# Performance work log

Hardware: AMD Instinct MI355X
Metric: run time of the kernel (lower is better)

## Reference

```python
import jax, jax.numpy as jnp
from jax import lax
import numpy as np

D_MODEL = 2048
BATCH = 4
SEQ = 2048
DEPTH = 2

GRID_W = 64
CTX_LEN = 256
HEAD_DIM = 128
NA_HEADS = 6
MLA_HEADS = 5
RET_HEADS = 5
NA_WIDTH = NA_HEADS * HEAD_DIM
MLA_WIDTH = MLA_HEADS * HEAD_DIM
RET_WIDTH = RET_HEADS * HEAD_DIM
MIX_WIDTH = NA_WIDTH + MLA_WIDTH + RET_WIDTH
NA_WIN_R = 8
NA_WIN_C = 16
NA_QB = 16
NA_BAND = 2 * NA_WIN_C
MLA_Q_RANK = 512
MLA_KV_RANK = 512
MLA_NOPE = 128
MLA_ROPE = 64
MLA_V = 128
RET_CHUNK = 128
RET_DK = HEAD_DIM
D_FF = 5632
CONV_W = 3
ROPE_BASE = 10000.0
Q_BLOCK = 128
LN_EPS = 1e-5
RMS_EPS = 1e-6
NEG_INF = -1e30
DEEPNORM_ALPHA = (2 * DEPTH) ** 0.25
DEEPNORM_BETA = (8 * DEPTH) ** -0.25
IN_SPLITS = (NA_WIDTH, NA_WIDTH, NA_WIDTH, MLA_Q_RANK, MLA_KV_RANK, MLA_ROPE, RET_WIDTH, RET_WIDTH, RET_WIDTH, RET_WIDTH)
IN_WIDTH = sum(IN_SPLITS)


def layer_norm(x, g, b):
    xf = x.astype(jnp.float32)
    mu = xf.mean(-1, keepdims=True)
    var = jnp.square(xf - mu).mean(-1, keepdims=True)
    return ((xf - mu) * lax.rsqrt(var + LN_EPS) * g + b).astype(x.dtype)


def rms_norm(x, g):
    xf = x.astype(jnp.float32)
    return (xf * lax.rsqrt(jnp.square(xf).mean(-1, keepdims=True) + RMS_EPS) * g).astype(x.dtype)


def head_norm(x):
    xf = x.astype(jnp.float32)
    mu = xf.mean(-1, keepdims=True)
    var = jnp.square(xf - mu).mean(-1, keepdims=True)
    return ((xf - mu) * lax.rsqrt(var + LN_EPS)).astype(x.dtype)


def modulate(x, shift, scale):
    return x * (1.0 + scale) + shift


def split_heads(a, h):
    return a.reshape(a.shape[:-1] + (h, a.shape[-1] // h))


def split_cols(p):
    return jnp.split(p, [int(i) for i in np.cumsum(IN_SPLITS)[:-1]], axis=-1)


def axial_rope_tables(T, rot_dim):
    t = jnp.arange(T)
    row = (t // GRID_W).astype(jnp.float32)
    col = (t % GRID_W).astype(jnp.float32)
    nf = rot_dim // 4
    inv = ROPE_BASE ** (-jnp.arange(nf, dtype=jnp.float32) / nf)
    ar = row[:, None] * inv[None]
    ac = col[:, None] * inv[None]
    ang = jnp.concatenate([ar, ar, ac, ac], -1)
    return jnp.cos(ang), jnp.sin(ang)


def apply_rope(x, cos, sin):
    shape = (x.shape[1],) + (1,) * (x.ndim - 3) + (x.shape[-1],)
    cos = cos.reshape(shape)
    sin = sin.reshape(shape)
    half = x.shape[-1] // 2
    nf = half // 2

    def rot_half(y):
        return jnp.concatenate([-y[..., nf:], y[..., :nf]], -1)

    x_rot = jnp.concatenate([rot_half(x[..., :half]), rot_half(x[..., half:])], -1)
    return (x * cos + x_rot * sin).astype(x.dtype)


def dense_attention(q, k, v):
    B, Tq, H, dk = q.shape
    nb = Tq // Q_BLOCK
    scale = dk ** -0.5
    qb = q.reshape(B, nb, Q_BLOCK, H, dk).transpose(1, 0, 2, 3, 4)

    def block(q_blk):
        s = jnp.einsum('bqhd,bkhd->bhqk', q_blk, k).astype(jnp.float32) * scale
        p = jax.nn.softmax(s, axis=-1).astype(v.dtype)
        return jnp.einsum('bhqk,bkhd->bqhd', p, v)

    out = lax.map(block, qb)
    return out.transpose(1, 0, 2, 3, 4).reshape(B, Tq, H, v.shape[-1])


def neighborhood_attention(q, k, v, kc, vc, rpb):
    B, T, H, d = q.shape
    rows = T // GRID_W
    kr = min(NA_WIN_R, rows)
    ncb = GRID_W // NA_QB
    scale = d ** -0.5
    q_col = np.arange(GRID_W).reshape(ncb, NA_QB)
    col_start = np.clip(q_col - NA_WIN_C // 2, 0, GRID_W - NA_WIN_C)
    band_start = np.minimum(col_start[:, 0], GRID_W - NA_BAND)
    key_col = band_start[:, None] + np.arange(NA_BAND)[None]
    in_win = (key_col[:, None, :] >= col_start[..., None]) & (key_col[:, None, :] < col_start[..., None] + NA_WIN_C)
    dc_idx = np.clip(key_col[:, None, :] - q_col[..., None] + NA_WIN_C - 1, 0, 2 * NA_WIN_C - 2)
    mask = in_win[:, :, None, :]
    kg = k.reshape(B, rows, GRID_W, H, d)
    vg = v.reshape(B, rows, GRID_W, H, d)
    qg = q.reshape(B, rows, ncb, NA_QB, H, d).transpose(1, 0, 2, 3, 4, 5)
    n_loc = kr * NA_BAND

    def row_block(args):
        r, q_r = args
        r0 = jnp.clip(r - kr // 2, 0, rows - kr)
        k_r = lax.dynamic_slice_in_dim(kg, r0, kr, axis=1)[:, :, key_col]
        v_r = lax.dynamic_slice_in_dim(vg, r0, kr, axis=1)[:, :, key_col]
        dr_idx = r0 + jnp.arange(kr) - r + NA_WIN_R - 1
        bias = rpb[:, dr_idx[None, None, :, None], dc_idx[:, :, None, :]]
        s_loc = jnp.einsum('bjqhd,bkjchd->bhjqkc', q_r, k_r).astype(jnp.float32) * scale + bias.astype(jnp.float32)
        s_loc = jnp.where(mask, s_loc, NEG_INF)
        s_ctx = jnp.einsum('bjqhd,bnhd->bhjqn', q_r, kc).astype(jnp.float32) * scale
        s = jnp.concatenate([s_loc.reshape(B, H, ncb, NA_QB, n_loc), s_ctx], -1)
        p = jax.nn.softmax(s, axis=-1).astype(v.dtype)
        p_loc = p[..., :n_loc].reshape(B, H, ncb, NA_QB, kr, NA_BAND)
        out = jnp.einsum('bhjqkc,bkjchd->bjqhd', p_loc, v_r) + jnp.einsum('bhjqn,bnhd->bjqhd', p[..., n_loc:], vc)
        return out.reshape(B, GRID_W, H, d)

    out = lax.map(row_block, (jnp.arange(rows), qg))
    return out.transpose(1, 0, 2, 3, 4).reshape(B, T, H, d)


def mla_q(cq, g_q, w_uq, rope):
    q = split_heads(rms_norm(cq, g_q) @ w_uq, MLA_HEADS)
    q_nope, q_pe = q[..., :MLA_NOPE], q[..., MLA_NOPE:]
    if rope is not None:
        q_pe = apply_rope(q_pe, *rope)
    return jnp.concatenate([q_nope, q_pe], -1)


def mla_kv(ckv, kpe, g_kv, w_ukv, rope):
    kv = split_heads(rms_norm(ckv, g_kv) @ w_ukv, MLA_HEADS)
    k_nope, v = kv[..., :MLA_NOPE], kv[..., MLA_NOPE:]
    if rope is not None:
        kpe = apply_rope(kpe, *rope)
    kpe = jnp.broadcast_to(kpe[:, :, None, :], k_nope.shape[:-1] + (MLA_ROPE,))
    return jnp.concatenate([k_nope, kpe], -1), v


def retention_chunked(q, k, v, log_gamma, s0):
    B, T, H, _ = q.shape
    dv = v.shape[-1]
    L = RET_CHUNK
    n = T // L

    def chunks(a):
        return a.astype(jnp.float32).reshape(B, n, L, H, a.shape[-1]).transpose(1, 0, 3, 2, 4)

    pos = jnp.arange(L, dtype=jnp.float32)
    diff = pos[:, None] - pos[None, :]
    decay = jnp.where(diff >= 0, jnp.exp(jnp.maximum(diff, 0.0)[None] * log_gamma[:, None, None]), 0.0)
    q_dec = jnp.exp((pos + 1.0)[None] * log_gamma[:, None])[:, :, None]
    k_dec = jnp.exp((L - 1.0 - pos)[None] * log_gamma[:, None])[:, :, None]
    chunk_dec = jnp.exp(L * log_gamma)[:, None, None]

    def step(state, qkv):
        qi, ki, vi = qkv
        inner = jnp.einsum('bhlm,bhme->bhle', jnp.einsum('bhld,bhmd->bhlm', qi, ki) * decay, vi)
        cross = jnp.einsum('bhld,bhde->bhle', qi * q_dec, state)
        state = chunk_dec * state + jnp.einsum('bhld,bhle->bhde', ki * k_dec, vi)
        return state, inner + cross

    _, out = lax.scan(step, s0.astype(jnp.float32), (chunks(q), chunks(k), chunks(v)))
    return out.transpose(1, 0, 3, 2, 4).reshape(B, T, H, dv).astype(v.dtype)


def retention_final_state(k, v, log_gamma, reverse):
    C = k.shape[1]
    pos = jnp.arange(C, dtype=jnp.float32)
    steps = pos if reverse else (C - 1.0 - pos)
    w = jnp.exp(steps[None, :] * log_gamma[:, None])
    return jnp.einsum('bmhd,bmhe,hm->bhde', k.astype(jnp.float32), v.astype(jnp.float32), w)


def bidir_retention(q, k, v, lg_f, lg_b, s_f, s_b):
    flip = lambda a: jnp.flip(a, axis=1)
    o_f = retention_chunked(q, k, v, lg_f, s_f)
    o_b = flip(retention_chunked(flip(q), flip(k), flip(v), lg_b, s_b))
    return o_f + o_b


def conv_glu(h, w_up, conv_w, conv_b, w_down):
    T = h.shape[1]
    a, u = jnp.split(h @ w_up, 2, axis=-1)
    pad = CONV_W // 2
    ap = jnp.pad(a, ((0, 0), (pad, pad), (0, 0)))
    acc = conv_b
    for i in range(CONV_W):
        acc = acc + ap[:, i:i + T] * conv_w[i]
    return (jax.nn.silu(acc) * u) @ w_down


def setup_inputs(seed: int = 0) -> dict:
    key = jax.random.key(seed)
    ks = jax.random.split(key, 24)
    f32 = jnp.float32
    D = D_MODEL

    def normal(k, shape, scale):
        return jax.random.normal(k, shape, f32) * scale

    return {
        "x": normal(ks[0], (BATCH, SEQ, D), 1.0),
        "c": normal(ks[1], (BATCH, D), 1.0),
        "ctx": normal(ks[2], (BATCH, CTX_LEN, D), 1.0),
        "c_ctx": normal(ks[3], (D,), 1.0),
        "w_ada": normal(ks[4], (DEPTH, D, 6 * D), 0.5 * D ** -0.5),
        "b_ada": normal(ks[5], (DEPTH, 6 * D), 0.02),
        "w_in": normal(ks[6], (DEPTH, D, IN_WIDTH), D ** -0.5),
        "mla_q_norm": 1.0 + normal(ks[7], (DEPTH, MLA_Q_RANK), 0.02),
        "mla_kv_norm": 1.0 + normal(ks[8], (DEPTH, MLA_KV_RANK), 0.02),
        "w_uq": normal(ks[9], (DEPTH, MLA_Q_RANK, MLA_HEADS * (MLA_NOPE + MLA_ROPE)), MLA_Q_RANK ** -0.5),
        "w_ukv": normal(ks[10], (DEPTH, MLA_KV_RANK, MLA_HEADS * (MLA_NOPE + MLA_V)), MLA_KV_RANK ** -0.5),
        "na_rpb": normal(ks[11], (DEPTH, NA_HEADS, 2 * NA_WIN_R - 1, 2 * NA_WIN_C - 1), 0.02),
        "ret_decay": -5.0 - jnp.arange(RET_HEADS, dtype=f32) + normal(ks[12], (DEPTH, 2, RET_HEADS), 0.1),
        "w_o": normal(ks[13], (DEPTH, MIX_WIDTH, D), DEEPNORM_BETA * MIX_WIDTH ** -0.5),
        "ln1_g": 1.0 + normal(ks[14], (DEPTH, D), 0.02),
        "ln1_b": normal(ks[15], (DEPTH, D), 0.02),
        "w_up": normal(ks[16], (DEPTH, D, 2 * D_FF), D ** -0.5),
        "conv_w": normal(ks[17], (DEPTH, CONV_W, D_FF), CONV_W ** -0.5),
        "conv_b": normal(ks[18], (DEPTH, D_FF), 0.02),
        "w_down": normal(ks[19], (DEPTH, D_FF, D), DEEPNORM_BETA * D_FF ** -0.5),
        "ln2_g": 1.0 + normal(ks[20], (DEPTH, D), 0.02),
        "ln2_b": normal(ks[21], (DEPTH, D), 0.02),
    }


def reference(x, c, ctx, c_ctx, w_ada, b_ada, w_in, mla_q_norm, mla_kv_norm, w_uq, w_ukv, na_rpb, ret_decay,
              w_o, ln1_g, ln1_b, w_up, conv_w, conv_b, w_down, ln2_g, ln2_b):
    B, T, _ = x.shape
    rope_pe = axial_rope_tables(T, MLA_ROPE)
    rope_ret = axial_rope_tables(T, RET_DK)
    silu_c = jax.nn.silu(c)
    silu_cc = jax.nn.silu(c_ctx)
    ret_scale = RET_DK ** -0.5
# ... rest of the reference not shown
```

## Files before the change

kernel.hip:

```cpp
#include <hip/hip_runtime.h>
#include <hip/hip_cooperative_groups.h>
#include <cstdio>
namespace cg = cooperative_groups;

#define LAS __attribute__((address_space(3)))
#define DI __device__ __forceinline__
typedef unsigned short bf16_t;
typedef short bf16x8 __attribute__((ext_vector_type(8)));
typedef float f32x4 __attribute__((ext_vector_type(4)));
typedef float f32x2 __attribute__((ext_vector_type(2)));
typedef unsigned u32x2 __attribute__((ext_vector_type(2)));
typedef unsigned u32x4 __attribute__((ext_vector_type(4)));

constexpr int DM = 2048, TL = 2048, CL = 256, RB = 2304, MR = 9216;
constexpr int INW = 5952, INP = 6144, DFF = 5632;
constexpr int C_NAQ = 0, C_NAK = 768, C_NAV = 1536, C_CQ = 2304, C_CKV = 2816, C_KPE = 3328, C_RQ = 3392, C_RK = 4032, C_RV = 4672, C_RG = 5312;
constexpr float ALPHA = 1.4142135623730951f;

constexpr size_t al(size_t x) { return (x + 255) & ~(size_t)255; }
constexpr size_t WS_CTL = 0;
constexpr size_t CTL_BYTES = 32768;
constexpr size_t WS_QCTR = 16384;
constexpr size_t WS_MOD = CTL_BYTES;
constexpr size_t WS_TABM = al(WS_MOD + 2ull * 5 * 12288 * 4);
// ... 154 lines not shown
#define G_LDA(dst, b, h) do { _Pragma("unroll") for (int m = 0; m < 4; ++m) _Pragma("unroll") for (int k = 0; k < 2; ++k) dst[m][k] = *(const LAS bf16x8*)(lds + G_SA(b, h) + aoff + m * 2048 + k * 1024); } while (0)
#define G_LDB(dst, b, h) do { _Pragma("unroll") for (int n = 0; n < 2; ++n) _Pragma("unroll") for (int k = 0; k < 2; ++k) dst[n][k] = *(const LAS bf16x8*)(lds + G_SB(b, h) + boff + n * 2048 + k * 1024); } while (0)
#define G_MMA(ai, bj, At, Bt_) do { __builtin_amdgcn_s_setprio(1); _Pragma("unroll") for (int m = 0; m < 4; ++m) _Pragma("unroll") for (int n = 0; n < 2; ++n) _Pragma("unroll") for (int k = 0; k < 2; ++k) \
        acc[ai][bj][m][n] = __builtin_amdgcn_mfma_f32_16x16x32_bf16(Bt_[n][k], At[m][k], acc[ai][bj][m][n], 0, 0, 0); __builtin_amdgcn_s_setprio(0); } while (0)
#define G_WAIT_V(n) asm volatile("s_waitcnt vmcnt(" #n ")" ::: "memory")
#define G_WAIT_L(n) asm volatile("s_waitcnt lgkmcnt(" #n ")" ::: "memory")
#define G_BAR __builtin_amdgcn_s_barrier()
#define G_SCHED __builtin_amdgcn_sched_barrier(0)
    Unit cur, nxt; int ui = 0;
    if (!S.next(0, cur)) return;
    f32x4 acc[2][2][4][2];
#pragma unroll
    for (int a = 0; a < 2; ++a)
#pragma unroll
        for (int b = 0; b < 2; ++b)
#pragma unroll
            for (int m = 0; m < 4; ++m)
#pragma unroll
                for (int n = 0; n < 2; ++n) acc[a][b][m][n] = (f32x4){0.f, 0.f, 0.f, 0.f};
    bf16x8 At[4][2], B0[2][2], B1[2][2];
    const char* cA = (const char*)A + (size_t)cur.pm * tstepA + (cur.kq >= 0 ? cur.kq * qstep : 0); const char* cB = (const char*)Bt + (size_t)cur.pn * tstepB + (cur.kq >= 0 ? cur.kq * qstep : 0);
    int nt = cur.kq >= 0 ? ntQ : ntF;
    G_STAGE(G_SB(0, 0), cB, voffB); G_STAGE(G_SA(0, 0), cA, voffA); G_STAGE(G_SB(0, 1), cB + hstepB, voffB); G_STAGE(G_SA(0, 1), cA + hstepA, voffA);
    if (wr == 1) G_BAR;
    G_WAIT_V(4); G_BAR;
    G_STAGE(G_SB(1, 0), cB + kstep, voffB); G_STAGE(G_SA(1, 0), cA + kstep, voffA); G_STAGE(G_SB(1, 1), cB + hstepB + kstep, voffB);
    G_WAIT_V(6); G_BAR;
    for (;;) {
        const bool has_next = S.next(ui + 1, nxt);
        const char* nA = has_next ? (const char*)A + (size_t)nxt.pm * tstepA + (nxt.kq >= 0 ? nxt.kq * qstep : 0) : cA; const char* nB = has_next ? (const char*)Bt + (size_t)nxt.pn * tstepB + (nxt.kq >= 0 ? nxt.kq * qstep : 0) : cB;
        for (int t = 0; t < nt; t += 2) {
            const bool last = (t == nt - 2);
            const char* a1 = cA + (size_t)(t + 1) * kstep;
            const char* a2 = last ? nA : cA + (size_t)(t + 2) * kstep; const char* b2 = last ? nB : cB + (size_t)(t + 2) * kstep;
            const char* a3 = a2 + kstep; const char* b3 = b2 + kstep;
            G_LDB(B0, 0, 0); G_SCHED; G_LDA(At, 0, 0); G_STAGE(G_SA(1, 1), a1 + hstepA, voffA);
            G_WAIT_L(8); G_BAR; G_WAIT_L(0); G_MMA(0, 0, At, B0); G_BAR; G_SCHED;
            G_LDB(B1, 0, 1); G_STAGE(G_SB(0, 0), b2, voffB);
            G_BAR; G_WAIT_L(0); G_MMA(0, 1, At, B1); G_BAR;
            G_LDA(At, 0, 1); G_STAGE(G_SA(0, 0), a2, voffA);
            G_BAR; G_WAIT_L(0); G_MMA(1, 0, At, B0); G_BAR; G_SCHED;
            G_STAGE(G_SB(0, 1), b2 + hstepB, voffB);
            G_WAIT_V(6); G_BAR; G_MMA(1, 1, At, B1); G_BAR;
            G_LDB(B0, 1, 0); G_SCHED; G_LDA(At, 1, 0); G_STAGE(G_SA(0, 1), a2 + hstepA, voffA);
            G_WAIT_L(8); G_BAR; G_WAIT_L(0); G_MMA(0, 0, At, B0); G_BAR; G_SCHED;
            G_LDB(B1, 1, 1); G_STAGE(G_SB(1, 0), b3, voffB);
            G_BAR; G_WAIT_L(0); G_MMA(0, 1, At, B1); G_BAR;
            G_LDA(At, 1, 1); G_STAGE(G_SA(1, 0), a3, voffA);
            G_BAR; G_WAIT_L(0); G_MMA(1, 0, At, B0); G_BAR; G_SCHED;
            G_STAGE(G_SB(1, 1), b3 + hstepB, voffB);
            G_WAIT_V(6); G_BAR; G_MMA(1, 1, At, B1); G_BAR;
        }
        E(acc, cur, wr, wc, fr, fq);
        if (!has_next) break;
#pragma unroll
        for (int a = 0; a < 2; ++a)
#pragma unroll
            for (int b = 0; b < 2; ++b)
#pragma unroll
                for (int m = 0; m < 4; ++m)
#pragma unroll
                    for (int n = 0; n < 2; ++n) acc[a][b][m][n] = (f32x4){0.f, 0.f, 0.f, 0.f};
        cur = nxt; cA = nA; cB = nB; ++ui; nt = cur.kq >= 0 ? ntQ : ntF;
    }
    G_WAIT_V(0);
    if (wr == 0) G_BAR;
    G_BAR;
#undef G_SA
#undef G_SB
#undef G_STAGE
#undef G_LDA
#undef G_LDB
#undef G_MMA
}

DI void st_bf16x4(bf16_t* p, f32x4 v) { u32x2 w; w.x = cvt_pk_bf16(v[0], v[1]); w.y = cvt_pk_bf16(v[2], v[3]); *(u32x2*)p = w; }
DI void rope4(f32x4& v0, f32x4& v1, const float* tab  ) {
    const f32x4 t0 = *(const f32x4*)tab, t1 = *(const f32x4*)(tab + 4);
    const float c[4] = {t0[0], t0[2], t1[0], t1[2]}, s[4] = {t0[1], t0[3], t1[1], t1[3]};
#pragma unroll
    for (int j = 0; j < 4; ++j) { const float a = v0[j], b = v1[j]; v0[j] = a * c[j] - b * s[j]; v1[j] = b * c[j] + a * s[j]; }
}

struct EpiInproj {
    unsigned char* ws;
    DI void operator()(const f32x4 (&acc)[2][2][4][2], const Unit& u, int wr, int wc, int fr, int fq) const {
        bf16_t* P = (bf16_t*)(ws + WS_P);
        const int b = u.pm / 9;
#pragma unroll
        for (int ai = 0; ai < 2; ++ai)
#pragma unroll
            for (int m = 0; m < 4; ++m) {
                const int row = u.pm * BM + ai * HALF + wr * 64 + m * 16 + fr;
                const int r = row - b * RB; const bool lat = r >= CL; const int t = r - CL;
#pragma unroll
                for (int bj = 0; bj < 2; ++bj) {
                    const int colg = u.pn * BM + bj * HALF + wc * 32;
                    f32x4 v0 = acc[ai][bj][m][0], v1 = acc[ai][bj][m][1];
                    const int c0 = colg + 4 * fq;
                    if (colg >= INW) continue;
                    if (colg >= C_NAV && colg < C_CQ) {
                        bf16_t* vt = (bf16_t*)(ws + WS_VTNA) + ((size_t)b * 768 + (c0 - C_NAV)) * RB + r;
#pragma unroll
                        for (int j = 0; j < 4; ++j) { vt[(size_t)j * RB] = f2bf(v0[j]); vt[(size_t)(16 + j) * RB] = f2bf(v1[j]); }
                    } else if (colg >= C_RV && colg < C_RG) {
                        bf16_t* vt = (bf16_t*)(ws + WS_VTR) + ((size_t)b * 640 + (c0 - C_RV)) * RB + r;
#pragma unroll
                        for (int j = 0; j < 4; ++j) { vt[(size_t)j * RB] = f2bf(v0[j]); vt[(size_t)(16 + j) * RB] = f2bf(v1[j]); }
                    } else if (colg >= C_KPE && colg < C_RQ) {
                        if (lat) rope4(v0, v1, (const float*)(ws + WS_TABM) + ((size_t)t * 32 + ((colg - C_KPE) >> 5) * 16 + 4 * fq) * 2);
                        bf16_t* kp = (bf16_t*)(ws + WS_KPE) + (size_t)row * 64 + (c0 - C_KPE);
                        st_bf16x4(kp, v0); st_bf16x4(kp + 16, v1);
                    } else if (colg >= C_RQ && colg < C_RV) {
                        if (lat) rope4(v0, v1, (const float*)(ws + WS_TABR) + ((size_t)t * 64 + (((colg - C_RQ) & 127) >> 5) * 16 + 4 * fq) * 2);
                        if (colg >= C_RK) {
                            v0 *= 0.08838834764831845f; v1 *= 0.08838834764831845f;
                            bf16_t* kt = (bf16_t*)(ws + WS_KTR) + ((size_t)b * 640 + (c0 - C_RK)) * RB + r;
#pragma unroll
                            for (int j = 0; j < 4; ++j) { kt[(size_t)j * RB] = f2bf(v0[j]); kt[(size_t)(16 + j) * RB] = f2bf(v1[j]); }
                        }
                        st_bf16x4(P + (size_t)row * INP + c0, v0); st_bf16x4(P + (size_t)row * INP + c0 + 16, v1);
                    } else {
                        if (colg >= C_CQ && colg < C_KPE) {
                            float ss = v0[0] * v0[0] + v0[1] * v0[1] + v0[2] * v0[2] + v0[3] * v0[3] + v1[0] * v1[0] + v1[1] * v1[1] + v1[2] * v1[2] + v1[3] * v1[3];
                            ss += __shfl_xor(ss, 16); ss += __shfl_xor(ss, 32);
                            if (fq == 0) ((float*)(ws + WS_SSQ))[(size_t)row * 32 + ((colg - C_CQ) >> 5)] = ss;
                        }
                        st_bf16x4(P + (size_t)row * INP + c0, v0); st_bf16x4(P + (size_t)row * INP + c0 + 16, v1);
                    }
                }
            }
    }
};

DI float row_rstd(const unsigned char* ws, int row, int which, int fq) {
    const f32x4 s4 = *(const f32x4*)((const float*)(ws + WS_SSQ) + (size_t)row * 32 + which * 16 + fq * 4);
    float ss = s4[0] + s4[1] + s4[2] + s4[3];
    ss += __shfl_xor(ss, 16); ss += __shfl_xor(ss, 32);
    return rsqrtf(ss * (1.f / 512.f) + 1e-6f);
}

struct EpiQup {
    unsigned char* ws;
    DI void operator()(const f32x4 (&acc)[2][2][4][2], const Unit& u, int wr, int wc, int fr, int fq) const {
        bf16_t* Q = (bf16_t*)(ws + WS_QM);
        const int b = u.pm / 9;
#pragma unroll
        for (int ai = 0; ai < 2; ++ai)
#pragma unroll
            for (int m = 0; m < 4; ++m) {
                const int row = u.pm * BM + ai * HALF + wr * 64 + m * 16 + fr;
                const int r = row - b * RB; const bool lat = r >= CL; const int t = r - CL;
                const float rs = row_rstd(ws, row, 0, fq);
#pragma unroll
                for (int bj = 0; bj < 2; ++bj) {
                    const int colg = u.pn * BM + bj * HALF + wc * 32;
                    if (colg >= 960) continue;
                    f32x4 v0 = acc[ai][bj][m][0] * rs, v1 = acc[ai][bj][m][1] * rs;
                    const int hc = colg % 192;
                    if (hc >= 128 && lat) rope4(v0, v1, (const float*)(ws + WS_TABM) + ((size_t)t * 32 + ((hc - 128) >> 5) * 16 + 4 * fq) * 2);
                    st_bf16x4(Q + (size_t)row * 960 + colg + 4 * fq, v0); st_bf16x4(Q + (size_t)row * 960 + colg + 4 * fq + 16, v1);
                }
            }
    }
};

struct EpiKVup {
    unsigned char* ws;
    DI void operator()(const f32x4 (&acc)[2][2][4][2], const Unit& u, int wr, int wc, int fr, int fq) const {
        bf16_t* Km = (bf16_t*)(ws + WS_KM);
        const int b = u.pm / 9, head = u.pn;
#pragma unroll
        for (int ai = 0; ai < 2; ++ai)
#pragma unroll
            for (int m = 0; m < 4; ++m) {
                const int row = u.pm * BM + ai * HALF + wr * 64 + m * 16 + fr;
                const int r = row - b * RB;
                const float rs = row_rstd(ws, row, 1, fq);
                {
                    const f32x4 v0 = acc[ai][0][m][0] * rs, v1 = acc[ai][0][m][1] * rs;
                    bf16_t* kp = Km + (size_t)row * 640 + head * 128 + wc * 32 + 4 * fq;
                    st_bf16x4(kp, v0); st_bf16x4(kp + 16, v1);
                }
                {
                    const f32x4 v0 = acc[ai][1][m][0] * rs, v1 = acc[ai][1][m][1] * rs;
                    bf16_t* vt = (bf16_t*)(ws + WS_VTM) + ((size_t)b * 640 + head * 128 + wc * 32 + 4 * fq) * RB + r;
#pragma unroll
                    for (int j = 0; j < 4; ++j) { vt[(size_t)j * RB] = f2bf(v0[j]); vt[(size_t)(16 + j) * RB] = f2bf(v1[j]); }
                }
            }
    }
};

struct EpiResid {
    unsigned char* ws; const float* gate;
    const float* pg; const float* pb;
    DI void operator()(const f32x4 (&acc)[2][2][4][2], const Unit& u, int wr, int wc, int fr, int fq) const {
        float* X = (float*)(ws + WS_X);
        const int b = u.pm / 9; const int s = (u.pm % 9 == 0) ? 4 : b;
        if (u.kq >= 0) {
            float* PT = (float*)(ws + WS_PART) + ((size_t)u.kq * 1024 + b * 256) * DM;
#pragma unroll
// ... 422 lines not shown
                    for (int j = 0; j < 4; ++j) { const float pv = fast_exp2(sacc[qg][kb][j] * sl2 - mnew); sacc[qg][kb][j] = pv; ps += pv; }
                lsum[qg] = lsum[qg] * alpha + ps;
#pragma unroll
                for (int d = 0; d < 8; ++d) oacc[qg][d] *= alpha;
                u32x4 w; w.x = cvt_pk_bf16(sacc[qg][0][0], sacc[qg][0][1]); w.y = cvt_pk_bf16(sacc[qg][0][2], sacc[qg][0][3]);
                w.z = cvt_pk_bf16(sacc[qg][1][0], sacc[qg][1][1]); w.w = cvt_pk_bf16(sacc[qg][1][2], sacc[qg][1][3]);
                pb[qg] = __builtin_bit_cast(bf16x8, w);
            }
#pragma unroll
            for (int dh = 0; dh < 4; ++dh) {
                bf16x8 vfr[2];
#pragma unroll
                for (int d4 = 0; d4 < 2; ++d4) {
                    const int d = dh * 2 + d4;
                    const u32x2 lo = *(const LAS u32x2*)(vb_ + (d * 16 + r16) * VROW + (kc * 32 + q4 * 4) * 2);
                    const u32x2 hi = *(const LAS u32x2*)(vb_ + (d * 16 + r16) * VROW + (kc * 32 + 16 + q4 * 4) * 2);
                    u32x4 w; w.x = lo.x; w.y = lo.y; w.z = hi.x; w.w = hi.y;
                    vfr[d4] = __builtin_bit_cast(bf16x8, w);
                }
                __builtin_amdgcn_s_setprio(1);
#pragma unroll
                for (int d4 = 0; d4 < 2; ++d4) { const int d = dh * 2 + d4; oacc[0][d] = MFMA16(vfr[d4], pb[0], oacc[0][d]); oacc[1][d] = MFMA16(vfr[d4], pb[1], oacc[1][d]); }
                __builtin_amdgcn_s_setprio(0);
            }
        }
        if (kt + 1 < ntiles) DA_STORE(cur ^ 1);
        __syncthreads();
    }
#pragma unroll
    for (int qg = 0; qg < 2; ++qg) {
        float l = lsum[qg]; l += __shfl_xor(l, 16); l += __shfl_xor(l, 32);
        const float inv = 1.f / l;
        bf16_t* op = Ob + (size_t)(wid * 32 + qg * 16 + r16) * DM + q4 * 4;
#pragma unroll
        for (int d = 0; d < 8; ++d) st_bf16x4(op + d * 16, oacc[qg][d] * inv);
    }
#undef DA_LOAD
#undef DA_STORE
}

DI void phase_dense_attn(const Params& p, int l, LAS unsigned char* lds) {
    unsigned char* ws = p.ws;
    const bf16_t* P = (const bf16_t*)(ws + WS_P); bf16_t* ymix = (bf16_t*)(ws + WS_YMIX);
    const int n_lat = 4 * 5 * 8, n_ctx = (l == 0) ? (20 + 24) : 0;
    for (int it = blockIdx.x; it < n_lat + n_ctx; it += gridDim.x) {
        if (it < n_lat) {
            const int qb = it & 7, h = (it >> 3) % 5, b = it / 40; const size_t rowb = (size_t)b * RB, row0 = rowb + CL + qb * 256;
            dense_attn_item<192>(lds, (const bf16_t*)(ws + WS_QM) + row0 * 960 + h * 192, 960, (const bf16_t*)(ws + WS_KM) + rowb * 640 + h * 128, 640, (const bf16_t*)(ws + WS_KPE) + rowb * 64,
                                 (const bf16_t*)(ws + WS_VTM) + ((size_t)b * 640 + h * 128) * RB, RB, 0.07216878364870322f * 1.4426950408889634f, ymix + row0 * DM + 768 + h * 128);
        } else if (it < n_lat + 20) {
            const int i2 = it - n_lat, h = i2 % 5, b = i2 / 5; const size_t rowb = (size_t)b * RB;
            dense_attn_item<192>(lds, (const bf16_t*)(ws + WS_QM) + rowb * 960 + h * 192, 960, (const bf16_t*)(ws + WS_KM) + rowb * 640 + h * 128, 640, (const bf16_t*)(ws + WS_KPE) + rowb * 64,
                                 (const bf16_t*)(ws + WS_VTM) + ((size_t)b * 640 + h * 128) * RB, CL, 0.07216878364870322f * 1.4426950408889634f, ymix + rowb * DM + 768 + h * 128);
        } else {
            const int i2 = it - n_lat - 20, h = i2 % 6, b = i2 / 6; const size_t rowb = (size_t)b * RB;
            dense_attn_item<128>(lds, P + rowb * INP + C_NAQ + h * 128, INP, P + rowb * INP + C_NAK + h * 128, INP, nullptr,
                                 (const bf16_t*)(ws + WS_VTNA) + ((size_t)b * 768 + h * 128) * RB, CL, 0.08838834764831845f * 1.4426950408889634f, ymix + rowb * DM + h * 128);
        }
    }
}

DI bf16x8 scale_bf16x8(bf16x8 v, const float* w) {
    u32x4 o;
    o.x = cvt_pk_bf16(bf2f((bf16_t)v[0]) * w[0], bf2f((bf16_t)v[1]) * w[1]); o.y = cvt_pk_bf16(bf2f((bf16_t)v[2]) * w[2], bf2f((bf16_t)v[3]) * w[3]);
    o.z = cvt_pk_bf16(bf2f((bf16_t)v[4]) * w[4], bf2f((bf16_t)v[5]) * w[5]); o.w = cvt_pk_bf16(bf2f((bf16_t)v[6]) * w[6], bf2f((bf16_t)v[7]) * w[7]);
    return __builtin_bit_cast(bf16x8, o);
}
DI bf16x8 scale1_bf16x8(bf16x8 v, float w) {
    u32x4 o;
    o.x = cvt_pk_bf16(bf2f((bf16_t)v[0]) * w, bf2f((bf16_t)v[1]) * w); o.y = cvt_pk_bf16(bf2f((bf16_t)v[2]) * w, bf2f((bf16_t)v[3]) * w);
    o.z = cvt_pk_bf16(bf2f((bf16_t)v[4]) * w, bf2f((bf16_t)v[5]) * w); o.w = cvt_pk_bf16(bf2f((bf16_t)v[6]) * w, bf2f((bf16_t)v[7]) * w);
    return __builtin_bit_cast(bf16x8, o);
}
DI float ret_lg2(const Params& p, int l, int dir, int h) { return log1pf(-exp2f(p.in[12][(l * 2 + dir) * 5 + h])) * 1.4426950408889634f; }

DI void phase_ret_scan(const Params& p, int l, LAS unsigned char* lds) {
    const int tid = otid(), lane = tid & 63, wid = tid >> 6, r16 = lane & 15, q4 = lane >> 4;
    unsigned char* ws = p.ws;
    volatile LAS int* slot = (volatile LAS int*)(lds + LDS_CTRL + 64);
    unsigned* ctr = (unsigned*)(ws + WS_QCTR + 256 * (3 + l));
    constexpr int VRS = RB * 2 + 16;
    for (;;) {
        const int it = next_item(ctr, slot);
        if (it >= 160) break;
        const int dvb = it & 7, h = (it >> 3) % 5, b = it / 40, dkb = wid;
        {
            const bf16_t* vsrc = (const bf16_t*)(ws + WS_VTR) + ((size_t)b * 640 + h * 128 + dvb * 16) * RB;
            u32x4 t[9];
#pragma unroll
            for (int i = 0; i < 9; ++i) { const int cid = tid + i * 512, rr = cid / 288, cc = cid % 288; t[i] = *(const u32x4*)(vsrc + (size_t)rr * RB + cc * 8); }
#pragma unroll
            for (int i = 0; i < 9; ++i) { const int cid = tid + i * 512, rr = cid / 288, cc = cid % 288; *(LAS u32x4*)(lds + rr * VRS + cc * 16) = t[i]; }
        }
        const float lgF = ret_lg2(p, l, 0, h), lgB = ret_lg2(p, l, 1, h), gLf = exp2f(lgF * 128.f), gLb = exp2f(lgB * 128.f);
        float bfw[4], bbw[4], efw[8], ebw[8];
#pragma unroll
        for (int ks = 0; ks < 4; ++ks) { const int p0 = ks * 32 + q4 * 8; bfw[ks] = exp2f(lgF * (float)(127 - p0)); bbw[ks] = exp2f(lgB * (float)p0); }
#pragma unroll
        for (int e = 0; e < 8; ++e) { efw[e] = exp2f(-lgF * (float)e); ebw[e] = exp2f(lgB * (float)e); }
        const bf16_t* kt = (const bf16_t*)(ws + WS_KTR) + ((size_t)b * 640 + h * 128 + dkb * 16 + r16) * RB + q4 * 8;
        const LAS unsigned char* vl = lds + r16 * VRS + q4 * 16;
        bf16_t* sbf = (bf16_t*)(ws + WS_S) + ((size_t)((b * 5 + h) * 2 + 0) * 18) * 16384 + (dvb * 16 + r16) * 128 + dkb * 16 + q4 * 4;
        bf16_t* sbb = sbf + (size_t)18 * 16384;
        f32x4 stf = (f32x4){0.f, 0.f, 0.f, 0.f}, stb = stf;
        bf16x8 caf[4], cab[4];
#pragma unroll
        for (int ks = 0; ks < 4; ++ks) { caf[ks] = *(const bf16x8*)(kt + 0 * 128 + ks * 32); cab[ks] = *(const bf16x8*)(kt + 1 * 128 + ks * 32); }
        __syncthreads();
#pragma unroll 2
        for (int step = 0; step < 18; ++step) {
            const int cf = step, cb = step < 2 ? 1 - step : 19 - step;
            const int sn = step < 17 ? step + 1 : 17;
            const int cfn = sn, cbn = sn < 2 ? 1 - sn : 19 - sn;
            bf16x8 naf[4], nab[4];
#pragma unroll
            for (int ks = 0; ks < 4; ++ks) { naf[ks] = *(const bf16x8*)(kt + cfn * 128 + ks * 32); nab[ks] = *(const bf16x8*)(kt + cbn * 128 + ks * 32); }
            st_bf16x4(sbf + (size_t)cf * 16384, stf); st_bf16x4(sbb + (size_t)cb * 16384, stb);
            f32x4 uf = (f32x4){0.f, 0.f, 0.f, 0.f}, ub = uf;
#pragma unroll
            for (int ks = 0; ks < 4; ++ks) {
                float wf8[8], wb8[8];
#pragma unroll
                for (int e = 0; e < 8; ++e) { wf8[e] = bfw[ks] * efw[e]; wb8[e] = bbw[ks] * ebw[e]; }
                uf = MFMA16(scale_bf16x8(caf[ks], wf8), *(const LAS bf16x8*)(vl + (cf * 128 + ks * 32) * 2), uf);
                ub = MFMA16(scale_bf16x8(cab[ks], wb8), *(const LAS bf16x8*)(vl + (cb * 128 + ks * 32) * 2), ub);
            }
            stf = stf * gLf + uf; stb = stb * gLb + ub;
#pragma unroll
            for (int ks = 0; ks < 4; ++ks) { caf[ks] = naf[ks]; cab[ks] = nab[ks]; }
        }
    }
}

DI void ret_out_item(const Params& p, int l, int b, int h, int c, LAS unsigned char* lds) {
    const int tid = otid(), lane = tid & 63, wid = tid >> 6, r16 = lane & 15, q4 = lane >> 4;
    unsigned char* ws = p.ws;
    const bf16_t* P = (const bf16_t*)(ws + WS_P);
    const float lgf = ret_lg2(p, l, 0, h), lgb = ret_lg2(p, l, 1, h);
    const size_t rowb = (size_t)b * RB; const int tok0 = c * 128, tl = wid * 16 + r16;
    const size_t row = rowb + tok0 + tl;
    constexpr int RS = 272, MB = 128 * RS;
    {
        const bf16_t* Sf = (const bf16_t*)(ws + WS_S) + ((size_t)((b * 5 + h) * 2 + 0) * 18 + c) * 16384;
        const bf16_t* Sb = (const bf16_t*)(ws + WS_S) + ((size_t)((b * 5 + h) * 2 + 1) * 18 + c) * 16384;
        const bf16_t* Kc = P + (rowb + tok0) * INP + C_RK + h * 128;
        const bf16_t* Vc = (const bf16_t*)(ws + WS_VTR) + ((size_t)b * 640 + h * 128) * RB + tok0;
        u32x4 t0[4], t1[4], t2[4], t3[4];
#pragma unroll
        for (int i = 0; i < 4; ++i) {
            const int cid = tid + i * 512, rr = cid >> 4, cc = cid & 15;
            t0[i] = *(const u32x4*)(Sf + rr * 128 + cc * 8); t1[i] = *(const u32x4*)(Sb + rr * 128 + cc * 8);
            t2[i] = *(const u32x4*)(Kc + (size_t)rr * INP + cc * 8); t3[i] = *(const u32x4*)(Vc + (size_t)rr * RB + cc * 8);
        }
#pragma unroll
        for (int i = 0; i < 4; ++i) {
            const int cid = tid + i * 512, rr = cid >> 4, cc = cid & 15;
            *(LAS u32x4*)(lds + 0 * MB + rr * RS + cc * 16) = t0[i]; *(LAS u32x4*)(lds + 1 * MB + rr * RS + cc * 16) = t1[i];
            *(LAS u32x4*)(lds + 2 * MB + rr * RS + cc * 16) = t2[i]; *(LAS u32x4*)(lds + 3 * MB + rr * RS + cc * 16) = t3[i];
        }
    }
    bf16x8 qf[4], qff[4], qfb[4];
    const float qdf = exp2f(lgf * (float)(tl + 1)), qdb = exp2f(lgb * (float)(128 - tl));
#pragma unroll
    for (int ks = 0; ks < 4; ++ks) { qf[ks] = *(const bf16x8*)(P + row * INP + C_RQ + h * 128 + ks * 32 + q4 * 8); qff[ks] = scale1_bf16x8(qf[ks], qdf); qfb[ks] = scale1_bf16x8(qf[ks], qdb); }
    f32x4 oacc[8];
#pragma unroll
    for (int d = 0; d < 8; ++d) oacc[d] = (f32x4){0.f, 0.f, 0.f, 0.f};
    __syncthreads();
    const LAS unsigned char* sfp = lds + 0 * MB + r16 * RS + q4 * 16;
    const LAS unsigned char* sbp = lds + 1 * MB + r16 * RS + q4 * 16;
    const LAS unsigned char* kcp = lds + 2 * MB + r16 * RS + q4 * 16;
    const LAS unsigned char* vtp = lds + 3 * MB + r16 * RS + q4 * 8;
#pragma unroll
    for (int d = 0; d < 8; ++d)
#pragma unroll
        for (int ks = 0; ks < 4; ++ks) {
            oacc[d] = MFMA16(*(const LAS bf16x8*)(sfp + d * 16 * RS + ks * 64), qff[ks], oacc[d]);
            oacc[d] = MFMA16(*(const LAS bf16x8*)(sbp + d * 16 * RS + ks * 64), qfb[ks], oacc[d]);
        }
#pragma unroll
    for (int kc = 0; kc < 4; ++kc) {
        f32x4 s[2];
#pragma unroll
        for (int hf = 0; hf < 2; ++hf) {
            s[hf] = (f32x4){0.f, 0.f, 0.f, 0.f};
#pragma unroll
            for (int ks = 0; ks < 4; ++ks) s[hf] = MFMA16(*(const LAS bf16x8*)(kcp + (2 * kc + hf) * 16 * RS + ks * 64), qf[ks], s[hf]);
#pragma unroll
            for (int j = 0; j < 4; ++j) {
                const int m = (2 * kc + hf) * 16 + q4 * 4 + j, d = tl - m;
                const float w = (d >= 0 ? exp2f(lgf * (float)d) : 0.f) + (d <= 0 ? exp2f(-lgb * (float)d) : 0.f);
                s[hf][j] *= w;
            }
        }
        u32x4 w4; w4.x = cvt_pk_bf16(s[0][0], s[0][1]); w4.y = cvt_pk_bf16(s[0][2], s[0][3]); w4.z = cvt_pk_bf16(s[1][0], s[1][1]); w4.w = cvt_pk_bf16(s[1][2], s[1][3]);
        const bf16x8 pb = __builtin_bit_cast(bf16x8, w4);
#pragma unroll
        for (int d = 0; d < 8; ++d) {
            const u32x2 lo = *(const LAS u32x2*)(vtp + d * 16 * RS + kc * 64), hi = *(const LAS u32x2*)(vtp + d * 16 * RS + kc * 64 + 32);
            u32x4 a4; a4.x = lo.x; a4.y = lo.y; a4.z = hi.x; a4.w = hi.y;
            oacc[d] = MFMA16(__builtin_bit_cast(bf16x8, a4), pb, oacc[d]);
        }
    }
    float sum = 0.f;
#pragma unroll
    for (int d = 0; d < 8; ++d) sum += oacc[d][0] + oacc[d][1] + oacc[d][2] + oacc[d][3];
    sum += __shfl_xor(sum, 16); sum += __shfl_xor(sum, 32);
    const float mu = sum * (1.f / 128.f);
    float sq = 0.f;
#pragma unroll
    for (int d = 0; d < 8; ++d) { oacc[d] -= mu; sq += oacc[d][0] * oacc[d][0] + oacc[d][1] * oacc[d][1] + oacc[d][2] * oacc[d][2] + oacc[d][3] * oacc[d][3]; }
    sq += __shfl_xor(sq, 16); sq += __shfl_xor(sq, 32);
// ... 156 lines not shown
            }
            if (local) {
#pragma unroll
                for (int hf = 0; hf < 2; ++hf)
#pragma unroll
                    for (int j = 0; j < 4; ++j) {
                        const int kcol = band + hf * 16 + q4 * 4 + j; const bool inw = kcol >= cs && kcol < cs + 16;
                        s[hf][j] = inw ? s[hf][j] * sl2 + bias8[hf * 4 + j] * 1.4426950408889634f : -1e30f;
                    }
            } else { s[0] *= sl2; s[1] *= sl2; }
            float mx = fmaxf(fmaxf(fmaxf(s[0][0], s[0][1]), fmaxf(s[0][2], s[0][3])), fmaxf(fmaxf(s[1][0], s[1][1]), fmaxf(s[1][2], s[1][3])));
            mx = fmaxf(mx, __shfl_xor(mx, 16)); mx = fmaxf(mx, __shfl_xor(mx, 32));
            const float mnew = fmaxf(mrun, mx), alpha = fast_exp2(mrun - mnew);
            mrun = mnew;
            float ps = 0.f;
#pragma unroll
            for (int hf = 0; hf < 2; ++hf)
#pragma unroll
                for (int j = 0; j < 4; ++j) { const float pv = fast_exp2(s[hf][j] - mnew); s[hf][j] = pv; ps += pv; }
            lsum = lsum * alpha + ps;
#pragma unroll
            for (int d = 0; d < 8; ++d) oacc[d] *= alpha;
            u32x4 w4; w4.x = cvt_pk_bf16(s[0][0], s[0][1]); w4.y = cvt_pk_bf16(s[0][2], s[0][3]); w4.z = cvt_pk_bf16(s[1][0], s[1][1]); w4.w = cvt_pk_bf16(s[1][2], s[1][3]);
            const bf16x8 pb = __builtin_bit_cast(bf16x8, w4);
            __builtin_amdgcn_s_setprio(1);
#pragma unroll
            for (int d = 0; d < 8; ++d) {
                const u32x2 lo = *(const LAS u32x2*)(vb_ + d * 16 * VROW), hi = *(const LAS u32x2*)(vb_ + d * 16 * VROW + 32);
                u32x4 a4; a4.x = lo.x; a4.y = lo.y; a4.z = hi.x; a4.w = hi.y;
                oacc[d] = MFMA16(__builtin_bit_cast(bf16x8, a4), pb, oacc[d]);
            }
            __builtin_amdgcn_s_setprio(0);
        }
        const int nb_ = (t + 1) % 3;
        if (t & 1) { if (t + 1 < ntl) NA_STORE(nb_, kstA, vstA); if (t + 3 < ntl) NA_LOAD(t + 3, kstA, vstA); }
        else       { if (t + 1 < ntl) NA_STORE(nb_, kstB, vstB); if (t + 3 < ntl) NA_LOAD(t + 3, kstB, vstB); }
        __syncthreads();
    }
#undef NA_TB
#undef NA_LOAD
#undef NA_STORE
    float lt = lsum; lt += __shfl_xor(lt, 16); lt += __shfl_xor(lt, 32);
    const float inv = 1.f / lt;
    bf16_t* op = (bf16_t*)(ws + WS_YMIX) + rowq * DM + h * 128 + q4 * 4;
#pragma unroll
    for (int d = 0; d < 8; ++d) st_bf16x4(op + d * 16, oacc[d] * inv);
}

DI void dense192_item(unsigned char* ws, LAS unsigned char* lds, int b, int h, int q0, int nk) {
    const size_t rowb = (size_t)b * RB, row0 = rowb + q0;
    dense_attn_item<192>(lds, (const bf16_t*)(ws + WS_QM) + row0 * 960 + h * 192, 960, (const bf16_t*)(ws + WS_KM) + rowb * 640 + h * 128, 640, (const bf16_t*)(ws + WS_KPE) + rowb * 64,
                         (const bf16_t*)(ws + WS_VTM) + ((size_t)b * 640 + h * 128) * RB, nk, 0.07216878364870322f * 1.4426950408889634f, (bf16_t*)(ws + WS_YMIX) + row0 * DM + 768 + h * 128);
}
DI void phase_mixers(const Params& p, int l, LAS unsigned char* lds) {
    unsigned char* ws = p.ws;
    volatile LAS int* slot = (volatile LAS int*)(lds + LDS_CTRL + 64);
    unsigned* ctr = (unsigned*)(ws + WS_QCTR + 256 * (1 + l));
    const int nc = (l == 0) ? 18 : 16, n_ro = 20 * nc, n_na = 384, n_ctx = (l == 0) ? 44 : 0;
    const int e0 = 160, e1 = e0 + n_ro, e2 = e1 + n_na, e3 = e2 + n_ctx;
    int it = next_item(ctr, slot);
    while (it < e0) { dense192_item(ws, lds, it / 40, (it >> 3) % 5, CL + (it & 7) * 256, RB); it = next_item(ctr, slot); }
    while (it < e1) { const int i2 = it - e0, c = (i2 % nc) + (18 - nc), bh = i2 / nc; ret_out_item(p, l, bh / 5, bh % 5, c, lds); it = next_item(ctr, slot); }
    while (it < e2) { const int i2 = it - e1; na_block_item(p, l, i2 / 96, (i2 >> 4) % 6, i2 & 15, lds); it = next_item(ctr, slot); }
    if (l == 0) {
        while (it < e2 + 20) { const int i2 = it - e2; dense192_item(ws, lds, i2 / 5, i2 % 5, 0, CL); it = next_item(ctr, slot); }
        while (it < e3) {
            const int i2 = it - e2 - 20, h = i2 % 6, b = i2 / 6; const size_t rowb = (size_t)b * RB;
            const bf16_t* P = (const bf16_t*)(ws + WS_P);
            dense_attn_item<128>(lds, P + rowb * INP + C_NAQ + h * 128, INP, P + rowb * INP + C_NAK + h * 128, INP, nullptr,
                                 (const bf16_t*)(ws + WS_VTNA) + ((size_t)b * 768 + h * 128) * RB, CL, 0.08838834764831845f * 1.4426950408889634f, (bf16_t*)(ws + WS_YMIX) + rowb * DM + h * 128);
            it = next_item(ctr, slot);
        }
    }
}

#define IN(k) (true)
#define SEAM(k) do { if ((k) != 19) xcd_barrier(bar); } while (0)
template <int L>
DI void layer_body(const Params& p, LAS unsigned char* lds, cg::grid_group& grid, const XcdBarrier& bar) {
        constexpr int l = L; constexpr int pb = 2 + 9 * l; constexpr bool last = (l == 1);
        unsigned char* ws = p.ws; asm volatile("" : "+s"(ws));
        const float* mod = (const float*)(ws + WS_MOD);
        if (IN(pb + 0)) {
            Sched S; S.init(36, 24, 0); EpiInproj E{ws};
            gemm_phase(lds, (const bf16_t*)(ws + WS_H), DM, (const bf16_t*)(ws + WS_WIN) + (size_t)l * 6144 * 2048, 2048, S, E);
            SEAM(pb + 0);
        }
        if (IN(pb + 1)) {
            { Sched S; S.init(36, 4, 0); EpiQup E{ws}; gemm_phase(lds, (const bf16_t*)(ws + WS_P) + C_CQ, INP, (const bf16_t*)(ws + WS_WUQ) + (size_t)l * 1024 * 512, 512, S, E); }
            { Sched S; S.init(36, 5, 0); EpiKVup E{ws}; gemm_phase(lds, (const bf16_t*)(ws + WS_P) + C_CKV, INP, (const bf16_t*)(ws + WS_WUKV) + (size_t)l * 1280 * 512, 512, S, E); }
            phase_ret_scan(p, l, lds);
            SEAM(pb + 1);
        }
        if (IN(pb + 2)) { phase_mixers(p, l, lds); SEAM(pb + 2); }
        if (IN(pb + 3)) {
            Sched S; S.init(32, 8, 1, last ? 0 : 1); EpiResid E{ws, mod + (size_t)(l * 5) * 12288 + 2 * 2048, l == 0 ? nullptr : p.in[20], l == 0 ? nullptr : p.in[21]};
            gemm_phase(lds, (const bf16_t*)(ws + WS_YMIX), DM, (const bf16_t*)(ws + WS_WO) + (size_t)l * 2048 * 2048, 2048, S, E);
            SEAM(pb + 3);
        }
        if (IN(pb + 4)) { phase_ln(p, p.in[14] + l * DM, p.in[15] + l * DM, mod + (size_t)(l * 5) * 12288 + 3 * 2048, last, false, last ? nullptr : mod + (size_t)(l * 5 + 4) * 12288 + 2 * 2048, nullptr, nullptr); SEAM(pb + 4); }
        if (IN(pb + 5)) {
            Sched S; S.init(last ? 32 : 36, 44, last); EpiUpGlu E{ws, p.in[17] + (size_t)l * 3 * DFF, p.in[18] + (size_t)l * DFF};
            gemm_phase<EpiUpGlu, true>(lds, (const bf16_t*)(ws + WS_H), DM, (const bf16_t*)(ws + WS_WUP) + (size_t)l * 11264 * 2048, 2048, S, E);
            SEAM(pb + 5);
        }
        if (IN(pb + 7)) {
            Sched S; S.init(32, 8, 1, last ? 0 : 1); EpiResid E{ws, mod + (size_t)(l * 5) * 12288 + 5 * 2048, p.in[14] + l * DM, p.in[15] + l * DM};
            { Unit u0; for (int i = 0; i < 2; ++i) if (S.next(i, u0)) glu_fix_panel(p, l, u0.pm);
              asm volatile("s_waitcnt vmcnt(0)" ::: "memory"); __syncthreads(); }
            gemm_phase(lds, (const bf16_t*)(ws + WS_G), DFF, (const bf16_t*)(ws + WS_WDN) + (size_t)l * 2048 * 5632, 5632, S, E);
            SEAM(pb + 7);
        }
        if (IN(pb + 8)) { phase_ln(p, p.in[20] + l * DM, p.in[21] + l * DM, mod + (size_t)((last ? 0 : l + 1) * 5) * 12288, last, last, last ? nullptr : mod + (size_t)(l * 5 + 4) * 12288 + 5 * 2048, p.in[14] + l * DM, p.in[15] + l * DM); SEAM(pb + 8); }
    }

__global__ void __launch_bounds__(512, 2) fwd_kernel(Params p) {
    extern __shared__ __attribute__((aligned(16))) unsigned char smem[];
    LAS unsigned char* lds = (LAS unsigned char*)smem;
    cg::grid_group grid = cg::this_grid();
    if (threadIdx.x < 32) ((volatile LAS unsigned*)(lds + LDS_CTRL))[threadIdx.x] = 0u;
    __syncthreads();
    const XcdBarrier bar = xcd_barrier_post((unsigned*)(p.ws + WS_CTL), (volatile LAS unsigned*)(lds + LDS_CTRL));
    if (p.ph_lo == 0x7fffffff) grid.sync();
    if (IN(0)) { phase_prep(p, lds); xcd_barrier(bar); }
    if (IN(1)) { phase_init_x(p); SEAM(1); }
    layer_body<0>(p, lds, grid, bar);
    layer_body<1>(p, lds, grid, bar);
}

extern "C" void kernel_launch(void* const* d_in, const int* in_sizes, int n_in, void* d_out, int out_size, void* d_ws, size_t ws_size, hipStream_t stream) {
    static int grid = 0;
    if (grid == 0) {
        if (n_in != 22 || ws_size < WS_END) { fprintf(stderr, "kernel_launch: need 22 inputs and %zu bytes of workspace (got %d, %zu)\n", (size_t)WS_END, n_in, ws_size); grid = -1; return; }
        int dev = 0, cus = 0, per_cu = 0;
        hipGetDevice(&dev); hipDeviceGetAttribute(&cus, hipDeviceAttributeMultiprocessorCount, dev);
        if (hipFuncSetAttribute((const void*)fwd_kernel, hipFuncAttributeMaxDynamicSharedMemorySize, LDS_BYTES) != hipSuccess) { fprintf(stderr, "kernel_launch: hipFuncSetAttribute failed\n"); grid = -1; return; }
        hipOccupancyMaxActiveBlocksPerMultiprocessor(&per_cu, (const void*)fwd_kernel, 512, LDS_BYTES);
        if (per_cu < 1) { fprintf(stderr, "kernel_launch: occupancy query says %d blocks per CU\n", per_cu); per_cu = 1; }
        grid = cus * 1;
        (void)hipGetLastError();
    }
    if (grid < 0) return;
    if (hipMemsetAsync((char*)d_ws + WS_CTL, 0, CTL_BYTES, stream) != hipSuccess) { fprintf(stderr, "kernel_launch: memset failed\n"); return; }
    Params p{};
    for (int i = 0; i < 22; ++i) p.in[i] = (const float*)d_in[i];
    p.out = (float*)d_out; p.ws = (unsigned char*)d_ws; p.ph_lo = 0; p.ph_hi = 20;
    void* args[] = {&p};
    hipError_t e = hipLaunchCooperativeKernel((const void*)fwd_kernel, dim3(grid), dim3(512), args, LDS_BYTES, stream);
    if (e != hipSuccess) fprintf(stderr, "cooperative launch failed: %s (grid %d)\n", hipGetErrorString(e), grid);
}
```

Measured before the change: 2.679 ms.

## Transpose V/K epilogue stores through LDS and split retention scan by direction

The in-projection epilogue used to write the transposed V (neighbourhood attention and retention) and K (retention) tiles with strided 2-byte global stores. It now stages each 16x32 fragment in a spare LDS area, so each lane issues one coalesced 16-byte row store. Separately, the retention state scan splits the forward and backward directions into separate work items, doubling the item count and halving per-item work and registers. This raises parallelism, but each item now reloads the V chunk into LDS, so that traffic is duplicated.

```diff
diff --git a/kernel.hip b/kernel.hip
--- a/kernel.hip
+++ b/kernel.hip
@@ -260,8 +260,18 @@
     for (int j = 0; j < 4; ++j) { const float a = v0[j], b = v1[j]; v0[j] = a * c[j] - b * s[j]; v1[j] = b * c[j] + a * s[j]; }
 }
 
+DI void st_tr16x32(LAS unsigned char* area, bf16_t* dst_f0_t0  , f32x4 v0, f32x4 v1, int fr, int fq, int lane) {
+    const unsigned p01 = cvt_pk_bf16(v0[0], v0[1]), p23 = cvt_pk_bf16(v0[2], v0[3]), q01 = cvt_pk_bf16(v1[0], v1[1]), q23 = cvt_pk_bf16(v1[2], v1[3]);
+    LAS bf16_t* w = (LAS bf16_t*)(area + (4 * fq) * 32 + fr * 2);
+    w[0 * 16] = (bf16_t)(p01 & 0xffffu); w[1 * 16] = (bf16_t)(p01 >> 16); w[2 * 16] = (bf16_t)(p23 & 0xffffu); w[3 * 16] = (bf16_t)(p23 >> 16);
+    w[16 * 16] = (bf16_t)(q01 & 0xffffu); w[17 * 16] = (bf16_t)(q01 >> 16); w[18 * 16] = (bf16_t)(q23 & 0xffffu); w[19 * 16] = (bf16_t)(q23 >> 16);
+    asm volatile("s_waitcnt lgkmcnt(0)" ::: "memory");
+    const u32x4 row = *(const LAS u32x4*)(area + (lane >> 1) * 32 + (lane & 1) * 16);
+    asm volatile("" ::: "memory");
+    *(u32x4*)(dst_f0_t0 + (size_t)(lane >> 1) * RB + (lane & 1) * 8) = row;
+}
 struct EpiInproj {
-    unsigned char* ws;
+    unsigned char* ws; LAS unsigned char* spare;
     DI void operator()(const f32x4 (&acc)[2][2][4][2], const Unit& u, int wr, int wc, int fr, int fq) const {
         bf16_t* P = (bf16_t*)(ws + WS_P);
         const int b = u.pm / 9;
@@ -278,13 +288,9 @@
                     const int c0 = colg + 4 * fq;
                     if (colg >= INW) continue;
                     if (colg >= C_NAV && colg < C_CQ) {
-                        bf16_t* vt = (bf16_t*)(ws + WS_VTNA) + ((size_t)b * 768 + (c0 - C_NAV)) * RB + r;
-#pragma unroll
-                        for (int j = 0; j < 4; ++j) { vt[(size_t)j * RB] = f2bf(v0[j]); vt[(size_t)(16 + j) * RB] = f2bf(v1[j]); }
+                        st_tr16x32(spare + (wr * 4 + wc) * 1024, (bf16_t*)(ws + WS_VTNA) + ((size_t)b * 768 + (colg - C_NAV)) * RB + (r - fr), v0, v1, fr, fq, fq * 16 + fr);
                     } else if (colg >= C_RV && colg < C_RG) {
-                        bf16_t* vt = (bf16_t*)(ws + WS_VTR) + ((size_t)b * 640 + (c0 - C_RV)) * RB + r;
-#pragma unroll
-                        for (int j = 0; j < 4; ++j) { vt[(size_t)j * RB] = f2bf(v0[j]); vt[(size_t)(16 + j) * RB] = f2bf(v1[j]); }
+                        st_tr16x32(spare + (wr * 4 + wc) * 1024, (bf16_t*)(ws + WS_VTR) + ((size_t)b * 640 + (colg - C_RV)) * RB + (r - fr), v0, v1, fr, fq, fq * 16 + fr);
                     } else if (colg >= C_KPE && colg < C_RQ) {
                         if (lat) rope4(v0, v1, (const float*)(ws + WS_TABM) + ((size_t)t * 32 + ((colg - C_KPE) >> 5) * 16 + 4 * fq) * 2);
                         bf16_t* kp = (bf16_t*)(ws + WS_KPE) + (size_t)row * 64 + (c0 - C_KPE);
@@ -293,9 +299,7 @@
                         if (lat) rope4(v0, v1, (const float*)(ws + WS_TABR) + ((size_t)t * 64 + (((colg - C_RQ) & 127) >> 5) * 16 + 4 * fq) * 2);
                         if (colg >= C_RK) {
                             v0 *= 0.08838834764831845f; v1 *= 0.08838834764831845f;
-                            bf16_t* kt = (bf16_t*)(ws + WS_KTR) + ((size_t)b * 640 + (c0 - C_RK)) * RB + r;
-#pragma unroll
-                            for (int j = 0; j < 4; ++j) { kt[(size_t)j * RB] = f2bf(v0[j]); kt[(size_t)(16 + j) * RB] = f2bf(v1[j]); }
+                            st_tr16x32(spare + (wr * 4 + wc) * 1024, (bf16_t*)(ws + WS_KTR) + ((size_t)b * 640 + (colg - C_RK)) * RB + (r - fr), v0, v1, fr, fq, fq * 16 + fr);
                         }
                         st_bf16x4(P + (size_t)row * INP + c0, v0); st_bf16x4(P + (size_t)row * INP + c0 + 16, v1);
                     } else {
@@ -884,8 +888,8 @@
     constexpr int VRS = RB * 2 + 16;
     for (;;) {
         const int it = next_item(ctr, slot);
-        if (it >= 160) break;
-        const int dvb = it & 7, h = (it >> 3) % 5, b = it / 40, dkb = wid;
+        if (it >= 320) break;
+        const int dvb = it & 7, dir = (it >> 3) & 1, h = (it >> 4) % 5, b = it / 80, dkb = wid;
         {
             const bf16_t* vsrc = (const bf16_t*)(ws + WS_VTR) + ((size_t)b * 640 + h * 128 + dvb * 16) * RB;
             u32x4 t[9];
@@ -894,42 +898,36 @@
 #pragma unroll
             for (int i = 0; i < 9; ++i) { const int cid = tid + i * 512, rr = cid / 288, cc = cid % 288; *(LAS u32x4*)(lds + rr * VRS + cc * 16) = t[i]; }
         }
-        const float lgF = ret_lg2(p, l, 0, h), lgB = ret_lg2(p, l, 1, h), gLf = exp2f(lgF * 128.f), gLb = exp2f(lgB * 128.f);
-        float bfw[4], bbw[4], efw[8], ebw[8];
-#pragma unroll
-        for (int ks = 0; ks < 4; ++ks) { const int p0 = ks * 32 + q4 * 8; bfw[ks] = exp2f(lgF * (float)(127 - p0)); bbw[ks] = exp2f(lgB * (float)p0); }
-#pragma unroll
-        for (int e = 0; e < 8; ++e) { efw[e] = exp2f(-lgF * (float)e); ebw[e] = exp2f(lgB * (float)e); }
+        const float lg = ret_lg2(p, l, dir, h), gL = exp2f(lg * 128.f);
+        float wt[4][8];
+#pragma unroll
+        for (int ks = 0; ks < 4; ++ks)
+#pragma unroll
+            for (int e = 0; e < 8; ++e) { const int pp = ks * 32 + q4 * 8 + e; wt[ks][e] = exp2f(lg * (float)(dir == 0 ? 127 - pp : pp)); }
         const bf16_t* kt = (const bf16_t*)(ws + WS_KTR) + ((size_t)b * 640 + h * 128 + dkb * 16 + r16) * RB + q4 * 8;
         const LAS unsigned char* vl = lds + r16 * VRS + q4 * 16;
-        bf16_t* sbf = (bf16_t*)(ws + WS_S) + ((size_t)((b * 5 + h) * 2 + 0) * 18) * 16384 + (dvb * 16 + r16) * 128 + dkb * 16 + q4 * 4;
-        bf16_t* sbb = sbf + (size_t)18 * 16384;
-        f32x4 stf = (f32x4){0.f, 0.f, 0.f, 0.f}, stb = stf;
-        bf16x8 caf[4], cab[4];
-#pragma unroll
-        for (int ks = 0; ks < 4; ++ks) { caf[ks] = *(const bf16x8*)(kt + 0 * 128 + ks * 32); cab[ks] = *(const bf16x8*)(kt + 1 * 128 + ks * 32); }
+        bf16_t* sb = (bf16_t*)(ws + WS_S) + ((size_t)((b * 5 + h) * 2 + dir) * 18) * 16384 + (dvb * 16 + r16) * 128 + dkb * 16 + q4 * 4;
+        f32x4 st = (f32x4){0.f, 0.f, 0.f, 0.f};
+        bf16x8 ca[4];
+        { const int c0 = dir == 0 ? 0 : 1;
+#pragma unroll
+          for (int ks = 0; ks < 4; ++ks) ca[ks] = *(const bf16x8*)(kt + c0 * 128 + ks * 32); }
         __syncthreads();
 #pragma unroll 2
         for (int step = 0; step < 18; ++step) {
-            const int cf = step, cb = step < 2 ? 1 - step : 19 - step;
+            const int c = dir == 0 ? step : (step < 2 ? 1 - step : 19 - step);
             const int sn = step < 17 ? step + 1 : 17;
-            const int cfn = sn, cbn = sn < 2 ? 1 - sn : 19 - sn;
-            bf16x8 naf[4], nab[4];
-#pragma unroll
-            for (int ks = 0; ks < 4; ++ks) { naf[ks] = *(const bf16x8*)(kt + cfn * 128 + ks * 32); nab[ks] = *(const bf16x8*)(kt + cbn * 128 + ks * 32); }
-            st_bf16x4(sbf + (size_t)cf * 16384, stf); st_bf16x4(sbb + (size_t)cb * 16384, stb);
-            f32x4 uf = (f32x4){0.f, 0.f, 0.f, 0.f}, ub = uf;
-#pragma unroll
-            for (int ks = 0; ks < 4; ++ks) {
-                float wf8[8], wb8[8];
-#pragma unroll
-                for (int e = 0; e < 8; ++e) { wf8[e] = bfw[ks] * efw[e]; wb8[e] = bbw[ks] * ebw[e]; }
-                uf = MFMA16(scale_bf16x8(caf[ks], wf8), *(const LAS bf16x8*)(vl + (cf * 128 + ks * 32) * 2), uf);
-                ub = MFMA16(scale_bf16x8(cab[ks], wb8), *(const LAS bf16x8*)(vl + (cb * 128 + ks * 32) * 2), ub);
-            }
-            stf = stf * gLf + uf; stb = stb * gLb + ub;
-#pragma unroll
-            for (int ks = 0; ks < 4; ++ks) { caf[ks] = naf[ks]; cab[ks] = nab[ks]; }
+            const int cn = dir == 0 ? sn : (sn < 2 ? 1 - sn : 19 - sn);
+            bf16x8 na_[4];
+#pragma unroll
+            for (int ks = 0; ks < 4; ++ks) na_[ks] = *(const bf16x8*)(kt + cn * 128 + ks * 32);
+            st_bf16x4(sb + (size_t)c * 16384, st);
+            f32x4 u = (f32x4){0.f, 0.f, 0.f, 0.f};
+#pragma unroll
+            for (int ks = 0; ks < 4; ++ks) u = MFMA16(scale_bf16x8(ca[ks], wt[ks]), *(const LAS bf16x8*)(vl + (c * 128 + ks * 32) * 2), u);
+            st = st * gL + u;
+#pragma unroll
+            for (int ks = 0; ks < 4; ++ks) ca[ks] = na_[ks];
         }
     }
 }
@@ -1252,7 +1250,7 @@
         unsigned char* ws = p.ws; asm volatile("" : "+s"(ws));
         const float* mod = (const float*)(ws + WS_MOD);
         if (IN(pb + 0)) {
-            Sched S; S.init(36, 24, 0); EpiInproj E{ws};
+            Sched S; S.init(36, 24, 0); EpiInproj E{ws, lds + 131072};
             gemm_phase(lds, (const bf16_t*)(ws + WS_H), DM, (const bf16_t*)(ws + WS_WIN) + (size_t)l * 6144 * 2048, 2048, S, E);
             SEAM(pb + 0);
         }
```

Measured after the change: 2.674 ms. No clear change (-0.2%).
